# Optimization experiments

Hardware: AMD Instinct MI355X
Metric: run time of the kernel (lower is better)

## Reference

```python
import functools
import jax, jax.numpy as jnp
from jax import lax

D_MODEL = 1024
BATCH = 2
SEQ = 8192
DEPTH = 2
DEC_BATCH = 128
DEC_SEQ = 4
PAST_LEN = 16384

HEAD_DIM = 64
MIX_WIDTH = D_MODEL
MEM_HEADS = 4
MEM_WIDTH = MEM_HEADS * HEAD_DIM
MAIN_WIDTH = MIX_WIDTH - MEM_WIDTH
RWKV_HEADS = MAIN_WIDTH // HEAD_DIM
DECAY_LORA = 64
AAA_LORA = 64
GATE_LORA = 128
RWKV_COLS = 3 * MAIN_WIDTH + DECAY_LORA + AAA_LORA + GATE_LORA
A_IN_COLS = RWKV_COLS + MEM_WIDTH
SWA_Q_HEADS = MAIN_WIDTH // HEAD_DIM
SWA_KV_HEADS = 4
SWA_GROUP = SWA_Q_HEADS // SWA_KV_HEADS
KV_WIDTH = SWA_KV_HEADS * HEAD_DIM
WINDOW = 128
BLOCK = 128
N_MEM = 256
D_FF = 4 * D_MODEL
N_A = DEPTH // 2
N_B = DEPTH - N_A
ROPE_THETA = 10000.0
NORM_EPS = 1e-6
LNX_EPS = 6.4e-4
L2_EPS = 1e-12
ATTN_SCALE = HEAD_DIM ** -0.5


def rms_norm(x, g):
    xf = x.astype(jnp.float32)
    y = xf * lax.rsqrt(jnp.mean(xf * xf, axis=-1, keepdims=True) + NORM_EPS)
    return (y * g.astype(jnp.float32)).astype(x.dtype)


def rope(x, pos):
    half = HEAD_DIM // 2
    freqs = jnp.power(ROPE_THETA, -jnp.arange(half, dtype=jnp.float32) / half)
    ang = pos.astype(jnp.float32)[:, None] * freqs[None, :]
    cos, sin = jnp.cos(ang)[:, None, :], jnp.sin(ang)[:, None, :]
    xf = x.astype(jnp.float32)
    x1, x2 = xf[..., :half], xf[..., half:]
    return jnp.concatenate([x1 * cos - x2 * sin, x2 * cos + x1 * sin], axis=-1).astype(x.dtype)


def wkv_scan(r, w, k, v, a, b, S0):
    def step(S, inp):
        r_t, w_t, k_t, v_t, a_t, b_t = inp
        sa = jnp.einsum('bhij,bhj->bhi', S, a_t)
        S = S * w_t[:, :, None, :] + sa[..., None] * b_t[:, :, None, :] + v_t[..., None] * k_t[:, :, None, :]
        return S, jnp.einsum('bhij,bhj->bhi', S, r_t)
    xs = tuple(jnp.moveaxis(t, 1, 0) for t in (r, w, k, v, a, b))
    S, ys = lax.scan(step, S0, xs)
    return jnp.moveaxis(ys, 0, 1), S


def rwkv_time_mix(p, shift_prev, wkv_prev, mu, w_w2, w0, w_a2, a0, w_g2, k_k, k_a, r_k, lnx_w, lnx_b):
    B, T, _ = p.shape
    f32 = jnp.float32
    pf = p.astype(f32)
    prev = jnp.concatenate([shift_prev.astype(f32)[:, None], pf[:, :-1]], axis=1)
    ps = pf + (prev - pf) * mu.astype(f32)
    i1, i2, i3 = MAIN_WIDTH, 2 * MAIN_WIDTH, 3 * MAIN_WIDTH
    i4, i5 = i3 + DECAY_LORA, i3 + DECAY_LORA + AAA_LORA
    r, k, v, wd, ad, gd = jnp.split(ps, [i1, i2, i3, i4, i5], axis=-1)
    w_log = -jax.nn.softplus(-(w0.astype(f32) + jnp.tanh(wd) @ w_w2.astype(f32))) - 0.5
    decay = jnp.exp(-jnp.exp(w_log))
    a = jax.nn.sigmoid(a0.astype(f32) + ad @ w_a2.astype(f32))
    g = jax.nn.sigmoid(gd) @ w_g2.astype(f32)
    hs = lambda t: t.reshape(B, T, RWKV_HEADS, HEAD_DIM)
    kk = hs(k * k_k.astype(f32))
    kk = kk / jnp.maximum(jnp.linalg.norm(kk, axis=-1, keepdims=True), L2_EPS)
    k = k * (1.0 + (a - 1.0) * k_a.astype(f32))
    r_h, k_h, v_h, a_h = hs(r), hs(k), hs(v), hs(a)
    y, wkv = wkv_scan(r_h, hs(decay), k_h, v_h, -kk, kk * a_h, wkv_prev.astype(f32))
    mean = jnp.mean(y, axis=-1, keepdims=True)
    var = jnp.mean(jnp.square(y - mean), axis=-1, keepdims=True)
    y = ((y - mean) * lax.rsqrt(var + LNX_EPS)).reshape(B, T, MAIN_WIDTH) * lnx_w.astype(f32) + lnx_b.astype(f32)
    bonus = jnp.sum(r_h * k_h * r_k.astype(f32), axis=-1, keepdims=True) * v_h
    out = (y + bonus.reshape(B, T, MAIN_WIDTH)) * g
    return out.astype(p.dtype), p[:, -1], wkv.astype(wkv_prev.dtype)


def memory_kv(mem, g_norm, w_kv, g_knorm):
    B, M, _ = mem.shape
    kv = rms_norm(mem, g_norm) @ w_kv
    k = rms_norm(kv[..., :MEM_WIDTH].reshape(B, M, MEM_HEADS, HEAD_DIM), g_knorm)
    v = kv[..., MEM_WIDTH:].reshape(B, M, MEM_HEADS, HEAD_DIM)
    return k, v


def memory_attention(q, g_qnorm, mem_k, mem_v):
    B, T, _ = q.shape
    qh = rms_norm(q.reshape(B, T, MEM_HEADS, HEAD_DIM), g_qnorm)
    s = jnp.einsum('bthd,bmhd->bhtm', qh, mem_k, preferred_element_type=jnp.float32) * ATTN_SCALE
    p = jax.nn.softmax(s, axis=-1).astype(mem_v.dtype)
    return jnp.einsum('bhtm,bmhd->bthd', p, mem_v).reshape(B, T, MEM_WIDTH)


def sink_attention(q, k, v, mask, sinks):
    s = jnp.einsum('...qhgd,...khd->...hgqk', q, k, preferred_element_type=jnp.float32) * ATTN_SCALE
    s = jnp.where(mask[..., None, None, :, :], s, -jnp.inf)
    sink = sinks.astype(jnp.float32).reshape(SWA_KV_HEADS, SWA_GROUP, 1, 1)
    m = jnp.maximum(jnp.max(s, axis=-1, keepdims=True), sink)
    p = jnp.exp(s - m)
    p = p / (jnp.sum(p, axis=-1, keepdims=True) + jnp.exp(sink - m))
    return jnp.einsum('...hgqk,...khd->...qhgd', p.astype(v.dtype), v)


def swa_prompt_context(k, v):
    B, T = k.shape[:2]
    nb = T // BLOCK
    def band(t):
        tr = jnp.concatenate([jnp.zeros_like(t[:, :BLOCK]), t], axis=1)
        tr = tr.reshape(B, nb + 1, BLOCK, SWA_KV_HEADS, HEAD_DIM)
        return jnp.concatenate([tr[:, :-1], tr[:, 1:]], axis=2)
    kb, vb = band(k), band(v)
    blk = jnp.arange(nb)[:, None] * BLOCK
    qpos = blk + jnp.arange(BLOCK)[None, :]
    kpos = blk - BLOCK + jnp.arange(2 * BLOCK)[None, :]
    rel = qpos[:, :, None] - kpos[:, None, :]
    mask = (rel >= 0) & (rel < WINDOW) & (kpos[:, None, :] >= 0)
    def attend(q, sinks):
        qb = q.reshape(B, nb, BLOCK, SWA_KV_HEADS, SWA_GROUP, HEAD_DIM)
        return sink_attention(qb, kb, vb, mask, sinks).reshape(B, T, MAIN_WIDTH)
    win = min(WINDOW, T)
    return attend, k[:, T - win:], v[:, T - win:]


def swa_sample_context(k, v, k_buf, v_buf):
    B, T = k.shape[:2]
    W = k_buf.shape[1]
    kc = jnp.concatenate([k_buf.astype(k.dtype), k], axis=1)
    vc = jnp.concatenate([v_buf.astype(v.dtype), v], axis=1)
    qpos = PAST_LEN + jnp.arange(T)
    kpos = PAST_LEN - W + jnp.arange(W + T)
    rel = qpos[:, None] - kpos[None, :]
    mask = (rel >= 0) & (rel < WINDOW)
    def attend(q, sinks):
        qh = q.reshape(B, T, SWA_KV_HEADS, SWA_GROUP, HEAD_DIM)
        return sink_attention(qh, kc, vc, mask, sinks).reshape(B, T, MAIN_WIDTH)
    return attend, kc[:, T:], vc[:, T:]


def trunk(x, pos, mem_k, mem_v, shift0, wkv0, make_swa, *, norm_mix, norm_mlp, w_out, w_up, w_down,
          mem_qnorm, w_in_a, shift_mu, w_w2, w0, w_a2, a0, w_g2, k_k, k_a, r_k, lnx_w, lnx_b,
          w_in_b, swa_qnorm, sinks, kv_norm, w_kv, swa_knorm):
    B, T, _ = x.shape
    h = x
    new_shift, new_wkv = [], []
    attend = k_state = v_state = None
    for l in range(DEPTH):
        hn = rms_norm(h, norm_mix[l])
        if l < N_A:
            proj = hn @ w_in_a[l]
            main, sh, st = rwkv_time_mix(proj[..., :RWKV_COLS], shift0[l], wkv0[l], shift_mu[l], w_w2[l],
                                         w0[l], w_a2[l], a0[l], w_g2[l], k_k[l], k_a[l], r_k[l],
                                         lnx_w[l], lnx_b[l])
            new_shift.append(sh)
            new_wkv.append(st)
            q_mem = proj[..., RWKV_COLS:]
        else:
            j = l - N_A
            proj = hn @ w_in_b[j]
            q = rms_norm(proj[..., :MAIN_WIDTH].reshape(B, T, SWA_Q_HEADS, HEAD_DIM), swa_qnorm[j])
            main = attend(rope(q, pos), sinks[j])
            q_mem = proj[..., MAIN_WIDTH:]
        mem_o = memory_attention(q_mem, mem_qnorm[l], mem_k[l], mem_v[l])
        h = h + jnp.concatenate([main, mem_o], axis=-1) @ w_out[l]
        hn = rms_norm(h, norm_mlp[l])
        h = h + jnp.square(jax.nn.relu(hn @ w_up[l])) @ w_down[l]
        if l == N_A - 1:
            kv = rms_norm(h, kv_norm) @ w_kv
            k_sh = rope(rms_norm(kv[..., :KV_WIDTH].reshape(B, T, SWA_KV_HEADS, HEAD_DIM), swa_knorm), pos)
            v_sh = kv[..., KV_WIDTH:].reshape(B, T, SWA_KV_HEADS, HEAD_DIM)
            attend, k_state, v_state = make_swa(k_sh, v_sh)
    return h, jnp.stack(new_shift), jnp.stack(new_wkv), k_state, v_state


def setup_inputs(seed: int = 0) -> dict:
    key = jax.random.key(seed)
    ks = iter(jax.random.split(key, 48))
    def nrm(shape, scale=1.0):
        return jax.random.normal(next(ks), shape, jnp.float32) * scale
    def gain(shape):
        return 1.0 + nrm(shape, 0.05)
    def unif(shape, lo, hi):
        return jax.random.uniform(next(ks), shape, jnp.float32, lo, hi)
    win = min(WINDOW, PAST_LEN)
    return {
        "x_prompt": nrm((BATCH, SEQ, D_MODEL)),
        "x_sample": nrm((DEC_BATCH, DEC_SEQ, D_MODEL)),
        "state_rwkv_shift": nrm((N_A, DEC_BATCH, RWKV_COLS)),
        "state_rwkv_wkv": nrm((N_A, DEC_BATCH, RWKV_HEADS, HEAD_DIM, HEAD_DIM), 0.5),
        "cache_swa_k": nrm((DEC_BATCH, win, SWA_KV_HEADS, HEAD_DIM)),
        "cache_swa_v": nrm((DEC_BATCH, win, SWA_KV_HEADS, HEAD_DIM)),
        "cache_mem_k": nrm((DEPTH, DEC_BATCH, N_MEM, MEM_HEADS, HEAD_DIM)),
        "cache_mem_v": nrm((DEPTH, DEC_BATCH, N_MEM, MEM_HEADS, HEAD_DIM)),
        "mem_prompt": nrm((BATCH, N_MEM, D_MODEL)),
        "norm_mix": gain((DEPTH, D_MODEL)),
        "norm_mlp": gain((DEPTH, D_MODEL)),
        "w_out": nrm((DEPTH, MIX_WIDTH, D_MODEL), MIX_WIDTH ** -0.5),
        "w_up": nrm((DEPTH, D_MODEL, D_FF), D_MODEL ** -0.5),
        "w_down": nrm((DEPTH, D_FF, D_MODEL), D_FF ** -0.5),
        "mem_norm": gain((DEPTH, D_MODEL)),
        "w_mem_kv": nrm((DEPTH, D_MODEL, 2 * MEM_WIDTH), D_MODEL ** -0.5),
        "mem_qnorm": gain((DEPTH, HEAD_DIM)),
        "mem_knorm": gain((DEPTH, HEAD_DIM)),
        "w_in_a": nrm((N_A, D_MODEL, A_IN_COLS), D_MODEL ** -0.5),
        "shift_mu": unif((N_A, RWKV_COLS), 0.0, 1.0),
        "w_w2": nrm((N_A, DECAY_LORA, MAIN_WIDTH), 0.1),
        "w0": unif((N_A, MAIN_WIDTH), -6.5, -1.5),
        "w_a2": nrm((N_A, AAA_LORA, MAIN_WIDTH), AAA_LORA ** -0.5),
        "a0": nrm((N_A, MAIN_WIDTH), 0.1),
        "w_g2": nrm((N_A, GATE_LORA, MAIN_WIDTH), GATE_LORA ** -0.5),
        "k_k": 0.85 + nrm((N_A, MAIN_WIDTH), 0.05),
        "k_a": gain((N_A, MAIN_WIDTH)),
        "r_k": nrm((N_A, RWKV_HEADS, HEAD_DIM), 0.1),
        "lnx_w": gain((N_A, MAIN_WIDTH)),
        "lnx_b": nrm((N_A, MAIN_WIDTH), 0.02),
        "w_in_b": nrm((N_B, D_MODEL, MIX_WIDTH), D_MODEL ** -0.5),
        "swa_qnorm": gain((N_B, HEAD_DIM)),
        "sinks": nrm((N_B, SWA_Q_HEADS)),
# ... rest of the reference not shown
```

## Files before the change

### kernel.hip

```cpp
#include <hip/hip_runtime.h>
#include <cstdio>
#include <cstdint>
namespace pg8 {
#define PG8_LAS __attribute__((address_space(3)))
typedef unsigned short bf16_t;
typedef short bf16x8 __attribute__((ext_vector_type(8)));
typedef float f32x4 __attribute__((ext_vector_type(4)));
typedef unsigned u32x4 __attribute__((ext_vector_type(4)));
constexpr int BM = 256, BK = 64, HALF = 128, HTB = HALF * BK * 2  , STAGE_BYTES = 8 * HTB, NXCD = 8, WGM = 8;

__host__ __device__ __forceinline__ int lds_byte(int r, int c) { const int st = (r >> 4) * 2 + (c >> 5), rr = r & 15, cc = c & 31, ob = rr * 64 + cc * 2; return st * 1024 + (ob ^ (((ob >> 9) & 1) << 5)); }
__host__ __device__ __forceinline__ void stage_rc(int b, int& R, int& C) { const int st = b / 1024, sb = b % 1024, swz = sb ^ (((sb >> 9) & 1) << 5); R = (st >> 1) * 16 + swz / 64; C = (st & 1) * 32 + (swz % 64) / 2; }
__host__ __device__ __forceinline__ int perm32(int rho) { const int n = rho >> 4, i = rho & 15; return 8 * (i >> 2) + 4 * n + (i & 3); }

struct Unit { int pm, pn, kt0, nt; };
struct Gemm { const bf16_t* A; const bf16_t* Bt; int M, N, K; };

struct StaticOrder {
    int nM, nN, nwg, G, c, ntf;
    __host__ __device__ void init(int M, int N, int G_, int c_, int K_) { nM = M / BM; nN = N / BM; nwg = nM * nN; G = G_; c = c_; ntf = K_ / BK; }
    __host__ __device__ bool next(int i, Unit& u) const {
        const long L = (long)i * G + c; if (L >= nwg) return false;
        int wgid = (int)L; { const int q = nwg / NXCD, r = nwg % NXCD, xcd = wgid % NXCD, off = wgid / NXCD; wgid = (xcd < r ? xcd * (q + 1) : r * (q + 1) + (xcd - r) * q) + off; }
        const int nig = WGM * nN, gid = wgid / nig, fm = gid * WGM, gsz = (nM - fm) < WGM ? (nM - fm) : WGM;
// ... 799 lines not shown
        const float wdec = __expf(-__expf(-sp - 0.5f));
        const float a = fsigmoid(a0 + da);
        const float kkr = k * kkc; const float nrm = fmaxf(sqrtf(wave_sum(kkr * kkr)), 1e-12f); const float kk = kkr / nrm;
        const float kp = k * (1.0f + (a - 1.0f) * kac);
        const float asc = -kk, bsc = kk * a;
        const float bonus = wave_sum(r * kp * rkc);
        float sa = 0.f;
#pragma unroll
        for (int j = 0; j < 64; ++j) sa = fmaf(S[j], rdlane(asc, j), sa);
        const float vi = v;
        float y = 0.f;
#pragma unroll
        for (int j = 0; j < 64; ++j) { const float wj = rdlane(wdec, j), bj = rdlane(bsc, j), kj = rdlane(kp, j), rj = rdlane(r, j);
            S[j] = fmaf(S[j], wj, fmaf(sa, bj, vi * kj)); y = fmaf(S[j], rj, y); }
        const float mean = wave_sum(y) * (1.0f / 64.0f); const float dy = y - mean; const float var = wave_sum(dy * dy) * (1.0f / 64.0f);
        const float o = (dy * rsqrtf(var + 6.4e-4f) * lnw + lnb + bonus * vi) * gg;
        ((bf16*)(F.ws + WS_MIX))[(size_t)row * DM + col] = f2bf(o);
        asm volatile("" ::: "memory");
    }
    { GAS f32x4* sp = (GAS f32x4*)(F.out + O_SWKV + (((size_t)b * NH + h) * 64 + lane) * 64);
#pragma unroll
      for (int q = 0; q < 16; ++q) sp[q] = (f32x4){S[4 * q], S[4 * q + 1], S[4 * q + 2], S[4 * q + 3]}; }
    if (h == 0) { const bf16* lr = proj + (size_t)(RP + b * ST + ST - 1) * NCOLA; float* o = F.out + O_SSHIFT + (size_t)b * RWKV_COLS;
        for (int q = lane; q < RWKV_COLS; q += 64) o[q] = bf2f(lr[q]); }
}

__device__ __forceinline__ void rwkv_scan_chain(Frame& F, int bh, int w) {
    int lane_ = F.lane; asm volatile("" : "+v"(lane_)); const int lane = lane_, g = lane >> 4, c = lane & 15; const int b = bh / NH, h = bh % NH;
    f32x4 acc[4]; zero4(acc);
    const int vrow = 16 * w + c;
    auto recp = [&](int cc) -> unsigned char* { return F.ws + WS_REC + (size_t)((b * NH + h) * 128 + cc) * REC_BYTES; };
    constexpr int DPF = 4;
    bf16x8 pa[DPF][4][2]; v4u qa[DPF][2];
#define SCAN_LOAD(d, cc_) do { const unsigned char* rp_ = recp(cc_); \
        qa[d][0] = *(const GAS v4u*)(rp_ + REC_QS + (w * 64 + lane) * 32); qa[d][1] = *(const GAS v4u*)(rp_ + REC_QS + (w * 64 + lane) * 32 + 16); \
        _Pragma("unroll") for (int mt = 0; mt < 4; ++mt) _Pragma("unroll") for (int ks = 0; ks < 2; ++ks) pa[d][mt][ks] = *(const GAS bf16x8*)(rp_ + REC_PT + ((mt * 2 + ks) * 64 + lane) * 16); } while (0)
#pragma unroll
    for (int d = 0; d < DPF; ++d) SCAN_LOAD(d, d);
    for (int cc0 = 0; cc0 < 128; cc0 += DPF) {
#pragma unroll
        for (int d = 0; d < DPF; ++d) { const int cc = cc0 + d;
            unsigned char* sp_ = F.ws + WS_HB + (size_t)((b * NH + h) * 128 + cc) * 8192;
            v2u sb[4]; f32x4 nacc[4];
#pragma unroll
            for (int mt = 0; mt < 4; ++mt) sb[mt] = pack4(acc[mt]);
            nacc[0] = unpack4((v2u){qa[d][0].x, qa[d][0].y}); nacc[1] = unpack4((v2u){qa[d][0].z, qa[d][0].w}); nacc[2] = unpack4((v2u){qa[d][1].x, qa[d][1].y}); nacc[3] = unpack4((v2u){qa[d][1].z, qa[d][1].w});
#pragma unroll
            for (int mt = 0; mt < 4; ++mt) *(GAS v2u*)(sp_ + ((w * 2 + (mt >> 1)) * 64 + 16 * (2 * (mt & 1) + (g >> 1)) + c) * 16 + 8 * (g & 1)) = sb[mt];
            bf16x8 bf[2];
#pragma unroll
            for (int ks = 0; ks < 2; ++ks) { v4u t; t.x = sb[2 * ks].x; t.y = sb[2 * ks].y; t.z = sb[2 * ks + 1].x; t.w = sb[2 * ks + 1].y; bf[ks] = __builtin_bit_cast(bf16x8, t); }
#pragma unroll
            for (int mt = 0; mt < 4; ++mt) { nacc[mt] = mfma16(pa[d][mt][0], bf[0], nacc[mt]); nacc[mt] = mfma16(pa[d][mt][1], bf[1], nacc[mt]); acc[mt] = nacc[mt]; }
            if (cc + DPF < 128) SCAN_LOAD(d, cc + DPF);
        }
    }
#undef SCAN_LOAD
    float* o = F.out + O_PWKV + (((size_t)b * NH + h) * 64 + vrow) * 64;
#pragma unroll
    for (int mt = 0; mt < 4; ++mt) *(GAS f32x4*)(o + 16 * mt + 4 * g) = acc[mt];
}

__device__ __forceinline__ void rwkv_yout_item(Frame& F, int item) {
    int lane_ = F.lane; asm volatile("" : "+v"(lane_)); const int lane = lane_, g = lane >> 4, c = lane & 15; const int unit = item >> 2, w = item & 3;
    const int chunk = unit / NH, h = unit % NH, row0 = chunk * 64; const bool first = (chunk & 127) == 0;
    const unsigned char* rec = F.ws + WS_REC + (size_t)rec_index(chunk, h) * REC_BYTES; const unsigned char* srec = F.ws + WS_HB + (size_t)rec_index(chunk, h) * 8192;
    const bf16* proj = (const bf16*)(F.ws + WS_PROJ);
    f32x4 y[4], gt[4]; zero4(gt);
    { const v4u y01 = *(const GAS v4u*)(rec + REC_YL + (w * 64 + lane) * 32), y23 = *(const GAS v4u*)(rec + REC_YL + (w * 64 + lane) * 32 + 16);
      y[0] = unpack4((v2u){y01.x, y01.y}); y[1] = unpack4((v2u){y01.z, y01.w}); y[2] = unpack4((v2u){y23.x, y23.y}); y[3] = unpack4((v2u){y23.z, y23.w}); }
#pragma unroll
    for (int ks = 0; ks < 2; ++ks) { const bf16x8 a = *(const GAS bf16x8*)(rec + REC_RY + ((w * 2 + ks) * 64 + lane) * 16);
#pragma unroll
        for (int n = 0; n < 4; ++n) y[n] = mfma16(a, *(const GAS bf16x8*)(srec + ((n * 2 + ks) * 64 + lane) * 16), y[n]); }
    { const int t = 16 * w + c; const bf16* cr = proj + (size_t)(row0 + t) * NCOLA; const bf16* pr = (first && t == 0) ? nullptr : cr - NCOLA; const bf16* Wg2 = (const bf16*)(F.ws + WS_WG2);
#pragma unroll
      for (int ks = 0; ks < 4; ++ks) { const int l0 = 32 * ks + 8 * g; float x[8]; load_shift8(cr + 2432 + l0, pr ? pr + 2432 + l0 : nullptr, F.in[I_MU] + 2432 + l0, x);
#pragma unroll
          for (int i = 0; i < 8; ++i) x[i] = fsigmoid(x[i]);
          const bf16x8 ag = pack_frag(x);
#pragma unroll
          for (int n = 0; n < 4; ++n) gt[n] = mfma16(ag, *(const GAS bf16x8*)(Wg2 + (size_t)(h * 64 + 16 * n + c) * 128 + l0), gt[n]); } }
    float mean[4], rstd[4];
#pragma unroll
    for (int reg = 0; reg < 4; ++reg) { float s = (y[0][reg] + y[1][reg]) + (y[2][reg] + y[3][reg]); s = sum16(s); mean[reg] = s * (1.0f / 64.0f);
        float q = 0.f;
#pragma unroll
        for (int n = 0; n < 4; ++n) { const float d = y[n][reg] - mean[reg]; q += d * d; }
        q = sum16(q); rstd[reg] = rsqrtf(q * (1.0f / 64.0f) + 6.4e-4f); }
    bf16* mix = (bf16*)(F.ws + WS_MIX);
#pragma unroll
    for (int n = 0; n < 4; ++n) { const int col = h * 64 + 16 * n + c; const float lnw = F.in[I_LNW][col], lnb = F.in[I_LNB][col];
        const f32x4 bv = unpack4(*(const GAS v2u*)(rec + REC_BV + ((w * 64 + lane) * 4 + n) * 8));
#pragma unroll
        for (int reg = 0; reg < 4; ++reg) { const float o = ((y[n][reg] - mean[reg]) * rstd[reg] * lnw + lnb + bv[reg]) * gt[n][reg];
            mix[(size_t)(row0 + 16 * w + 4 * g + reg) * DM + col] = f2bf(o); } }
}

__device__ __forceinline__ int crow32(int r, int hi) { return (r & 3) + 8 * (r >> 2) + 4 * hi; }
template <bool MASKED, int GB>
__device__ __forceinline__ void flash32(const bf16x8 (&qf)[4], const bf16* Kp, int kstr, const bf16* VTp, int vstr, int kb_lo, int nblk, int qpos, float m0, float l0,
                                        f32x16& o0, f32x16& o1, float& lsum, int lane) {
    const int r32 = lane & 31, hh = lane >> 5;
    float m = m0, l = hh == 0 ? l0 : 0.f;
#pragma unroll
    for (int r = 0; r < 16; ++r) { o0[r] = 0.f; o1[r] = 0.f; }
    for (int b0 = 0; b0 < nblk; b0 += GB) {
        bf16x8 kf[GB][4]; v2u vf[GB][2][2][2];
#pragma unroll
        for (int i = 0; i < GB; ++i) if (b0 + i < nblk) { const int kb = kb_lo + 32 * (b0 + i);
#pragma unroll
            for (int ks = 0; ks < 4; ++ks) kf[i][ks] = *(const GAS bf16x8*)(Kp + (size_t)(kb + r32) * kstr + 16 * ks + 8 * hh);
#pragma unroll
            for (int s2 = 0; s2 < 2; ++s2)
#pragma unroll
                for (int dt = 0; dt < 2; ++dt) { const bf16* vp = VTp + (size_t)(32 * dt + r32) * vstr + kb + 16 * s2 + 4 * hh; vf[i][s2][dt][0] = *(const GAS v2u*)vp; vf[i][s2][dt][1] = *(const GAS v2u*)(vp + 8); } }
#pragma unroll
        for (int i = 0; i < GB; ++i) if (b0 + i < nblk) { const int kb = kb_lo + 32 * (b0 + i);
            f32x16 s;
#pragma unroll
            for (int r = 0; r < 16; ++r) s[r] = 0.f;
#pragma unroll
            for (int ks = 0; ks < 4; ++ks) s = mfma32(kf[i][ks], qf[ks], s);
            if (MASKED) {
#pragma unroll
                for (int r = 0; r < 16; ++r) { const int rel = qpos - (kb + crow32(r, hh)); if (rel < 0 || rel >= 128) s[r] = -1e30f; } }
            float bm = s[0];
#pragma unroll
            for (int r = 1; r < 16; ++r) bm = fmaxf(bm, s[r]);
            bm = max_x32(bm);
            const float mn = fmaxf(m, bm), alpha = __builtin_amdgcn_exp2f(m - mn); m = mn;
            float ps = 0.f;
#pragma unroll
            for (int r = 0; r < 16; ++r) { s[r] = __builtin_amdgcn_exp2f(s[r] - mn); ps += s[r]; }
            l = l * alpha + ps;
#pragma unroll
            for (int r = 0; r < 16; ++r) { o0[r] *= alpha; o1[r] *= alpha; }
#pragma unroll
            for (int s2 = 0; s2 < 2; ++s2) {
                v4u pw; pw.x = cvt_pk_bf16(s[8 * s2], s[8 * s2 + 1]); pw.y = cvt_pk_bf16(s[8 * s2 + 2], s[8 * s2 + 3]); pw.z = cvt_pk_bf16(s[8 * s2 + 4], s[8 * s2 + 5]); pw.w = cvt_pk_bf16(s[8 * s2 + 6], s[8 * s2 + 7]);
                const bf16x8 pb = __builtin_bit_cast(bf16x8, pw);
                { v4u aw; aw.x = vf[i][s2][0][0].x; aw.y = vf[i][s2][0][0].y; aw.z = vf[i][s2][0][1].x; aw.w = vf[i][s2][0][1].y; o0 = mfma32(__builtin_bit_cast(bf16x8, aw), pb, o0); }
                { v4u aw; aw.x = vf[i][s2][1][0].x; aw.y = vf[i][s2][1][0].y; aw.z = vf[i][s2][1][1].x; aw.w = vf[i][s2][1][1].y; o1 = mfma32(__builtin_bit_cast(bf16x8, aw), pb, o1); } }
        }
    }
    lsum = add_x32(l);
}
__device__ __forceinline__ void flash_store(bf16* dst  , int rstride, const f32x16& o0, const f32x16& o1, float lsum, int lane) {
    const int r32 = lane & 31, hh = lane >> 5; const float inv = 1.0f / lsum; bf16* p = dst + (size_t)r32 * rstride + 4 * hh;
#pragma unroll
    for (int k = 0; k < 4; ++k) { *(GAS v2u*)(p + 8 * k) = pack4((f32x4){o0[4 * k] * inv, o0[4 * k + 1] * inv, o0[4 * k + 2] * inv, o0[4 * k + 3] * inv});
        *(GAS v2u*)(p + 32 + 8 * k) = pack4((f32x4){o1[4 * k] * inv, o1[4 * k + 1] * inv, o1[4 * k + 2] * inv, o1[4 * k + 3] * inv}); }
}
__device__ __forceinline__ void memattn_prompt_task(Frame& F, int layer, int task) {
    int lane_ = F.lane; asm volatile("" : "+v"(lane_)); const int lane = lane_, r32 = lane & 31, hh = lane >> 5; const int hm = task & 3, qt = task >> 2;
    const int row = qt * 32 + r32, b = (qt * 32) >> 13;
    bf16x8 qf[4];
    if (layer == 0) { const bf16* qp = (const bf16*)(F.ws + WS_PROJ) + (size_t)row * NCOLA + RWKV_COLS + hm * 64; const float* gn = F.in[I_MQN];
        float x[4][8]; float ss = 0.f;
#pragma unroll
        for (int ks = 0; ks < 4; ++ks) { const v4u w = *(const GAS v4u*)(qp + 16 * ks + 8 * hh); const unsigned ww[4] = {w.x, w.y, w.z, w.w};
#pragma unroll
            for (int i = 0; i < 4; ++i) { x[ks][2 * i] = bflo(ww[i]); x[ks][2 * i + 1] = bfhi(ww[i]); ss += x[ks][2 * i] * x[ks][2 * i] + x[ks][2 * i + 1] * x[ks][2 * i + 1]; } }
        ss = add_x32(ss); const float rs = rsqrtf(ss * (1.0f / 64.0f) + 1e-6f) * C2Q;
#pragma unroll
        for (int ks = 0; ks < 4; ++ks) {
#pragma unroll
            for (int i = 0; i < 8; ++i) x[ks][i] *= rs * gn[16 * ks + 8 * hh + i];
            qf[ks] = pack_frag(x[ks]); }
    } else { const bf16* qp = (const bf16*)(F.ws + WS_Q1) + (size_t)row * DM + 768 + hm * 64;
#pragma unroll
        for (int ks = 0; ks < 4; ++ks) qf[ks] = *(const GAS bf16x8*)(qp + 16 * ks + 8 * hh); }
    const bf16* Kp = (const bf16*)(F.ws + WS_MK) + (size_t)((layer * 2 + b) * 4 + hm) * 256 * 64;
    const bf16* VTp = (const bf16*)(F.ws + WS_MVT) + (size_t)((layer * 2 + b) * 4 + hm) * 64 * 256;
    f32x16 o0, o1; float ls;
    flash32<false, 4>(qf, Kp, 64, VTp, 256, 0, 8, 0, -1e30f, 0.f, o0, o1, ls, lane);
    flash_store((bf16*)(F.ws + WS_MIX) + (size_t)(qt * 32) * DM + 768 + hm * 64, DM, o0, o1, ls, lane);
}
__device__ __forceinline__ void swa_prompt_task(Frame& F, int task) {
    int lane_ = F.lane; asm volatile("" : "+v"(lane_)); const int lane = lane_, r32 = lane & 31, hh = lane >> 5; const int hq = task % NH, qt = task / NH;
    const int b = qt >> 8, tq = (qt & 255) * 32, row = qt * 32 + r32, kvh = hq / 3;
    const bf16* qp = (const bf16*)(F.ws + WS_Q1) + (size_t)row * DM + hq * 64;
    bf16x8 qf[4];
#pragma unroll
    for (int ks = 0; ks < 4; ++ks) qf[ks] = *(const GAS bf16x8*)(qp + 16 * ks + 8 * hh);
    const bf16* Kp = (const bf16*)(F.ws + WS_K1) + (size_t)(b * T) * 256 + kvh * 64;
    const bf16* VTp = (const bf16*)(F.ws + WS_VT1) + (size_t)(b * 4 + kvh) * 64 * T;
    const int kb_lo = tq >= 128 ? tq - 128 : 0, nblk = (tq - kb_lo) / 32 + 1;
    const float sink = F.in[I_SINKS][hq] * LOG2E;
    f32x16 o0, o1; float ls;
    flash32<true, 3>(qf, Kp, 256, VTp, T, kb_lo, nblk, tq + r32, sink, 1.0f, o0, o1, ls, lane);
    flash_store((bf16*)(F.ws + WS_MIX) + (size_t)(qt * 32) * DM + hq * 64, DM, o0, o1, ls, lane);
}
template <int NQ, bool WINDOW>
__device__ __forceinline__ void small_attn(const LAS float* ql, LAS float* sc, int NKP, const float* k1, const float* v1, int kst1, int nk1, const bf16* k2, const bf16* v2, int kst2, int nk2,
                                           const float* sinkg  , bf16* out0, int ostride_q, int lane) {
    const int sub = lane >> 4, dq = lane & 15, nk = nk1 + nk2;
    f32x4 qv[NQ];
#pragma unroll
    for (int qi = 0; qi < NQ; ++qi) qv[qi] = *(const LAS f32x4*)(ql + qi * 64 + 4 * dq);
    constexpr int KBAT = NQ > 4 ? 4 : 8;
    for (int kg0 = 0; kg0 < nk1; kg0 += 4 * KBAT) { f32x4 kv[KBAT];
#pragma unroll
        for (int u = 0; u < KBAT; ++u) kv[u] = *(const GAS f32x4*)(k1 + (size_t)(kg0 + 4 * u + sub) * kst1 + 4 * dq);
#pragma unroll
        for (int u = 0; u < KBAT; ++u) { const int key = kg0 + 4 * u + sub;
#pragma unroll
            for (int qi = 0; qi < NQ; ++qi) { const f32x4 p = qv[qi] * kv[u]; const float s = sum16((p[0] + p[1]) + (p[2] + p[3])); if (dq == 0) sc[qi * NKP + key] = s; } } }
    for (int kg = nk1; kg < nk; kg += 4) { const int key = kg + sub; const f32x4 kv = unpack4(*(const GAS v2u*)(k2 + (size_t)(key - nk1) * kst2 + 4 * dq));
#pragma unroll
        for (int qi = 0; qi < NQ; ++qi) { const f32x4 p = qv[qi] * kv; const float s = sum16((p[0] + p[1]) + (p[2] + p[3])); if (dq == 0) sc[qi * NKP + key] = s; } }
    LDS_WAIT(); asm volatile("" ::: "memory");
#pragma unroll
    for (int qi = 0; qi < NQ; ++qi) { float sv[5]; const float sk_ = sinkg ? sinkg[qi >> 2] * LOG2E : -1e30f; float mx = sk_;
#pragma unroll
        for (int t = 0; t < 5; ++t) { const int key = lane + 64 * t; float s = -1e30f; if (key < nk) { s = sc[qi * NKP + key]; if (WINDOW) { const int i = qi & 3; if (key < i + 1 || key > 128 + i) s = -1e30f; } } sv[t] = s; mx = fmaxf(mx, s); }
        mx = wave_max(mx); float sum = 0.f;
#pragma unroll
        for (int t = 0; t < 5; ++t) { sv[t] = __builtin_amdgcn_exp2f(sv[t] - mx); sum += sv[t]; }
        sum = wave_sum(sum) + (sinkg ? __builtin_amdgcn_exp2f(sk_ - mx) : 0.f); const float inv = 1.0f / sum;
#pragma unroll
        for (int t = 0; t < 5; ++t) { const int key = lane + 64 * t; if (key < nk) sc[qi * NKP + key] = sv[t] * inv; } }
    LDS_WAIT(); asm volatile("" ::: "memory");
    f32x4 acc[NQ];
#pragma unroll
    for (int qi = 0; qi < NQ; ++qi) acc[qi] = (f32x4){0.f, 0.f, 0.f, 0.f};
    for (int kg0 = 0; kg0 < nk1; kg0 += 4 * KBAT) { f32x4 vv[KBAT];
#pragma unroll
        for (int u = 0; u < KBAT; ++u) vv[u] = *(const GAS f32x4*)(v1 + (size_t)(kg0 + 4 * u + sub) * kst1 + 4 * dq);
#pragma unroll
        for (int u = 0; u < KBAT; ++u) { const int key = kg0 + 4 * u + sub;
#pragma unroll
            for (int qi = 0; qi < NQ; ++qi) acc[qi] += vv[u] * sc[qi * NKP + key]; } }
    for (int kg = nk1; kg < nk; kg += 4) { const int key = kg + sub; const f32x4 vv = unpack4(*(const GAS v2u*)(v2 + (size_t)(key - nk1) * kst2 + 4 * dq));
#pragma unroll
        for (int qi = 0; qi < NQ; ++qi) acc[qi] += vv * sc[qi * NKP + key]; }
#pragma unroll
    for (int qi = 0; qi < NQ; ++qi) { f32x4 a = acc[qi];
#pragma unroll
        for (int e = 0; e < 4; ++e) { a[e] = add_x16(a[e]); a[e] = add_x32(a[e]); }
        if (sub == 0) *(GAS v2u*)(out0 + (size_t)(qi & 3) * ostride_q + (qi >> 2) * 64 + 4 * dq) = pack4(a); }
    LDS_WAIT(); asm volatile("" ::: "memory");
}
__device__ __forceinline__ void memattn_sample_task(Frame& F, int layer, int task, LAS float* wl  ) {
    int lane_ = F.lane; asm volatile("" : "+v"(lane_)); const int lane = lane_, b = task >> 2, hm = task & 3; LAS float* ql = wl; LAS float* sc = wl + 12 * 64;
#pragma unroll
    for (int i = 0; i < 4; ++i) { const int row = RP + b * ST + i; float x;
        if (layer == 0) { x = bf2f(((const bf16*)(F.ws + WS_PROJ))[(size_t)row * NCOLA + RWKV_COLS + hm * 64 + lane]); const float ss = wave_sum(x * x); x *= rsqrtf(ss * (1.0f / 64.0f) + 1e-6f) * C2Q * F.in[I_MQN][lane]; }
        else x = bf2f(((const bf16*)(F.ws + WS_Q1))[(size_t)row * DM + 768 + hm * 64 + lane]);
        ql[i * 64 + lane] = x; }
    LDS_WAIT(); asm volatile("" ::: "memory");
    const float* k1 = F.in[I_CMK] + (((size_t)layer * SB + b) * NMEM * 4 + hm) * 64; const float* v1 = F.in[I_CMV] + (((size_t)layer * SB + b) * NMEM * 4 + hm) * 64;
    small_attn<4, false>(ql, sc, 264, k1, v1, 256, 256, nullptr, nullptr, 0, 0, nullptr, (bf16*)(F.ws + WS_MIX) + (size_t)(RP + b * ST) * DM + 768 + hm * 64, DM, lane);
}
__device__ __forceinline__ void swa_sample_task(Frame& F, int task, LAS float* wl) {
    int lane_ = F.lane; asm volatile("" : "+v"(lane_)); const int lane = lane_, b = task >> 2, kvh = task & 3; LAS float* ql = wl; LAS float* sc = wl + 12 * 64;
#pragma unroll
    for (int qi = 0; qi < 12; ++qi) { const int i = qi & 3, gq = qi >> 2, hq = kvh * 3 + gq; const int row = RP + b * ST + i;
        ql[qi * 64 + lane] = bf2f(((const bf16*)(F.ws + WS_Q1))[(size_t)row * DM + hq * 64 + lane]); }
    LDS_WAIT(); asm volatile("" ::: "memory");
    const float* k1 = F.in[I_CSK] + ((size_t)b * 128 * 4 + kvh) * 64; const float* v1 = F.in[I_CSV] + ((size_t)b * 128 * 4 + kvh) * 64;
    const bf16* k2 = (const bf16*)(F.ws + WS_K1) + (size_t)(RP + b * ST) * 256 + kvh * 64; const bf16* v2 = (const bf16*)(F.ws + WS_V1) + (size_t)(RP + b * ST) * 256 + kvh * 64;
    small_attn<12, true>(ql, sc, 136, k1, v1, 256, 128, k2, v2, 256, 4, F.in[I_SINKS] + kvh * 3, (bf16*)(F.ws + WS_MIX) + (size_t)(RP + b * ST) * DM + kvh * 3 * 64, DM, lane);
}

constexpr int N_PHASES = 13;
template <int PM> __global__ void __launch_bounds__(NWAVES * 64, 2) yoco_fwd(Args args) {
    extern __shared__ __attribute__((aligned(16))) unsigned char lds[];
    Frame F;
    F.lds = (LAS unsigned char*)lds; F.lds_g = lds;
    F.wave = __builtin_amdgcn_readfirstlane((int)threadIdx.x >> 6); F.lane = mk_lane(); F.tid = F.wave * 64 + F.lane;
    F.G = gridDim.x; { const int bx = blockIdx.x; F.vcu = (F.G % 8 == 0) ? (bx % 8) * (F.G / 8) + bx / 8 : bx; }
    F.in = args.in; F.out = args.out; F.ws = args.ws; F.ctl = (gu32*)(args.ws + WS_CTL);
    for (int u = F.tid; u < (LDS_BYTES - LDSCTL_OFF) / 4; u += NWAVES * 64) ((LAS unsigned*)(F.lds + LDSCTL_OFF))[u] = 0u;
    __syncthreads();
    const int lo = args.ph_lo, hi = args.ph_hi;
    XcdBarrier bar; bar.wave0 = F.wave == 0; bar.bar = (unsigned*)(F.ctl + CW_BAR); bar.x = 0; bar.st = nullptr;
    bar = xcd_barrier_post((unsigned*)(F.ctl + CW_BAR), (volatile LAS unsigned*)(F.lds + MISC_OFF) + 8, F.wave == 0);
#define IN(k) (((PM >> (k)) & 1) && lo <= (k) && (k) < hi)
#ifndef MK_DUP
#define MK_DUP -1
#endif
#define PH_REP(k) ((MK_DUP == (k)) ? 2 : 1)
#define SEAM(k) do { if (IN(k) && IN((k) + 1)) xcd_barrier(bar); } while (0)
    const int gw = F.vcu * NWAVES + F.wave, NGW = F.G * NWAVES;
#define SSQ ((float*)(F.ws + WS_SSQ))
#define HB ((bf16*)(F.ws + WS_HB))
#define MIX ((bf16*)(F.ws + WS_MIX))
#define HH ((bf16*)(F.ws + WS_H))
#define PHASE_BEGIN() do { int z_ = 0; unsigned char* ws_ = args.ws; float* out_ = args.out; asm volatile("" : "+s"(z_), "+s"(ws_), "+s"(out_)); F.in = args.in + z_; F.ws = ws_; F.out = out_; \
                           F.lane = mk_lane(); F.tid = F.wave * 64 + F.lane; } while (0)

    if (IN(0)) for (int rep_ = 0; rep_ < PH_REP(0); ++rep_) { PHASE_BEGIN(); p0_prologue(F); } SEAM(0);

    if (IN(1)) for (int rep_ = 0; rep_ < PH_REP(1); ++rep_) { PHASE_BEGIN();
        { pg8::Gemm g{HB, (const bf16*)(F.ws + WS_WA), R, NCOLA, DM}; pg8::StaticOrder S; S.init(R, NCOLA, F.G, (int)blockIdx.x, DM);
          pg8::EpiScaleBf16<0> E{(bf16*)(F.ws + WS_PROJ), NCOLA, SSQ};
          pg8::gemm_phase<pg8::EpiScaleBf16<0>, pg8::StaticOrder, true, true>(F.lds + RING_OFF, g, S, E, F.wave, F.lane); }
#ifndef NO_MEMKV
        { pg8::Gemm g{(const bf16*)(F.ws + WS_MB), (const bf16*)(F.ws + WS_WM), 512, 1024, DM}; pg8::StaticOrder S; S.init(512, 1024, F.G, (int)blockIdx.x, DM);
          pg8::EpiMemKV E{F.ws, F.out, F.in[I_MKN]};
          pg8::gemm_phase<pg8::EpiMemKV, pg8::StaticOrder, true, true>(F.lds + RING_OFF, g, S, E, F.wave, F.lane); }
#endif
    } SEAM(1);

    if (IN(2)) for (int rep_ = 0; rep_ < ((MK_DUP == 2 || (MK_DUP >= 20 && MK_DUP < 30)) ? 2 : 1); ++rep_) { PHASE_BEGIN();
        const int half = F.wave >> 2; const int gw = F.vcu * NWAVES + F.wave, NGW = F.G * NWAVES;
        LAS unsigned char* hb = F.lds + half * PREP_HALF; LAS float* wtot = (LAS float*)(F.lds + WTOT_OFF + half * 1024);
        const int slim = (rep_ == 1 && MK_DUP == 21) ? 3 : (rep_ == 1 && MK_DUP == 22) ? 5 : 99;
        if (!(rep_ == 1 && MK_DUP == 20)) { LAS unsigned char* prow = F.lds + WTOT_OFF + 2048 + half * 512; PrepPf pf; if (F.vcu < NUNIT / 2) prep_issue(F, 2 * F.vcu + half, pf);
            for (int pi = F.vcu; pi < NUNIT / 2; pi += F.G) rwkv_prep_unit(F, 2 * pi + half, hb, wtot, prow, pf, pi + F.G < NUNIT / 2, 2 * (pi + F.G) + half, slim); }
        if (!(rep_ == 1 && (MK_DUP == 21 || MK_DUP == 22))) for (int t = gw; t < SB * NH + 2; t += NGW) {
            if (t < SB * NH) rwkv_sample_task(F, t);
            else { const int b = t - SB * NH; const bf16* lr = (const bf16*)(F.ws + WS_PROJ) + (size_t)(b * T + T - 1) * NCOLA; float* o = F.out + O_PSHIFT + (size_t)b * RWKV_COLS;
                for (int q = F.lane; q < RWKV_COLS; q += 64) o[q] = bf2f(lr[q]); } }
    } SEAM(2);

    if (IN(3)) for (int rep_ = 0; rep_ < ((MK_DUP == 30 || MK_DUP == 31) ? 2 : 1); ++rep_) { PHASE_BEGIN();
        const int nscan = NB * NH * 4;
        if (F.vcu < nscan) { if (F.wave == 0 && (rep_ == 0 || MK_DUP == 31)) rwkv_scan_chain(F, F.vcu >> 2, F.vcu & 3); }
        else if (rep_ == 0 || MK_DUP == 30) { const int ow = (F.vcu - nscan) * NWAVES + F.wave, NOW = (F.G - nscan) * NWAVES; LAS float* wl = (LAS float*)(F.lds + F.wave * 12288);
            for (int t = ow; t < 2048 + 512; t += NOW) { if (t < 2048) memattn_prompt_task(F, 0, t); else memattn_sample_task(F, 0, t - 2048, wl); } }
    } SEAM(3);

    if (IN(4)) for (int rep_ = 0; rep_ < PH_REP(4); ++rep_) { PHASE_BEGIN(); for (int it = gw; it < NUNIT * 4; it += NGW) rwkv_yout_item(F, it); } SEAM(4);

    if (IN(5)) for (int rep_ = 0; rep_ < PH_REP(5); ++rep_) { PHASE_BEGIN(); pg8::Gemm g{MIX, (const bf16*)(F.ws + WS_WOUT), R, DM, DM}; pg8::TailOrder S; S.init(F.G, (int)blockIdx.x, DM, S_K1);
        pg8::EpiResid E{F.in[I_XP], F.in[I_XS], RP, nullptr, HB, SSQ, (float*)(F.ws + WS_SLAB), S_K1};
        pg8::gemm_phase<pg8::EpiResid, pg8::TailOrder, true, true>(F.lds + RING_OFF, g, S, E, F.wave, F.lane); } SEAM(5);
    if (IN(6)) for (int rep_ = 0; rep_ < PH_REP(6); ++rep_) { PHASE_BEGIN(); finalize_sample(F, F.in[I_XS], S_K1, false); xcd_barrier(bar);
        pg8::Gemm g{HB, (const bf16*)(F.ws + WS_WUP), R, FF, DM}; pg8::StaticOrder S; S.init(R, FF, F.G, (int)blockIdx.x, DM);
        pg8::EpiScaleBf16<1> E{HH, FF, SSQ};
        pg8::gemm_phase<pg8::EpiScaleBf16<1>, pg8::StaticOrder, true, true>(F.lds + RING_OFF, g, S, E, F.wave, F.lane); } SEAM(6);
    if (IN(7)) { PHASE_BEGIN(); pg8::Gemm g{HH, (const bf16*)(F.ws + WS_WDN), R, DM, FF}; pg8::TailOrder S; S.init(F.G, (int)blockIdx.x, FF, S_K4);
        pg8::EpiResid E{nullptr, nullptr, RP, nullptr, HB, SSQ, (float*)(F.ws + WS_SLAB), S_K4, HB};
        pg8::gemm_phase<pg8::EpiResid, pg8::TailOrder, true, true>(F.lds + RING_OFF, g, S, E, F.wave, F.lane); } SEAM(7);

    if (IN(8)) for (int rep_ = 0; rep_ < PH_REP(8); ++rep_) { PHASE_BEGIN(); finalize_sample(F, nullptr, S_K4, false); xcd_barrier(bar);
        pg8::Gemm g{HB, (const bf16*)(F.ws + WS_WB), R, NCOLB, DM}; pg8::StaticOrder S; S.init(R, NCOLB, F.G, (int)blockIdx.x, DM);
        pg8::EpiL1 E{F.ws, F.out, F.in[I_QN], F.in[I_MQN] + 64, F.in[I_KN]};
        pg8::gemm_phase<pg8::EpiL1, pg8::StaticOrder, true, true>(F.lds + RING_OFF, g, S, E, F.wave, F.lane); } SEAM(8);

    if (IN(9)) for (int rep_ = 0; rep_ < PH_REP(9); ++rep_) { PHASE_BEGIN(); LAS float* wl = (LAS float*)(F.lds + F.wave * 12288);
        for (int t = gw; t < 6144 + 2048 + 512 + 512; t += NGW) {
            if (t < 6144) swa_prompt_task(F, t); else if (t < 8192) memattn_prompt_task(F, 1, t - 6144);
            else if (t < 8704) swa_sample_task(F, t - 8192, wl); else memattn_sample_task(F, 1, t - 8704, wl); }
    } SEAM(9);

    if (IN(10)) for (int rep_ = 0; rep_ < PH_REP(10); ++rep_) { PHASE_BEGIN(); pg8::Gemm g{MIX, (const bf16*)(F.ws + WS_WOUT) + (size_t)DM * DM, R, DM, DM}; pg8::TailOrder S; S.init(F.G, (int)blockIdx.x, DM, S_K1);
        pg8::EpiResid E{nullptr, nullptr, RP, nullptr, HB, SSQ, (float*)(F.ws + WS_SLAB), S_K1, HB};
        pg8::gemm_phase<pg8::EpiResid, pg8::TailOrder, true, true>(F.lds + RING_OFF, g, S, E, F.wave, F.lane); } SEAM(10);
    if (IN(11)) for (int rep_ = 0; rep_ < PH_REP(11); ++rep_) { PHASE_BEGIN(); finalize_sample(F, nullptr, S_K1, false); xcd_barrier(bar);
        pg8::Gemm g{HB, (const bf16*)(F.ws + WS_WUP) + (size_t)DM * FF, R, FF, DM}; pg8::StaticOrder S; S.init(R, FF, F.G, (int)blockIdx.x, DM);
        pg8::EpiScaleBf16<1> E{HH, FF, SSQ};
        pg8::gemm_phase<pg8::EpiScaleBf16<1>, pg8::StaticOrder, true, true>(F.lds + RING_OFF, g, S, E, F.wave, F.lane); } SEAM(11);
    if (IN(12)) for (int rep_ = 0; rep_ < PH_REP(12); ++rep_) { PHASE_BEGIN(); pg8::Gemm g{HH, (const bf16*)(F.ws + WS_WDN) + (size_t)DM * FF, R, DM, FF}; pg8::TailOrder S; S.init(F.G, (int)blockIdx.x, FF, S_K4);
        pg8::EpiResid E{nullptr, nullptr, RP, F.out + O_Y, nullptr, nullptr, (float*)(F.ws + WS_SLAB), S_K4, HB};
        pg8::gemm_phase<pg8::EpiResid, pg8::TailOrder, true, true>(F.lds + RING_OFF, g, S, E, F.wave, F.lane);
        xcd_barrier(bar); finalize_sample(F, nullptr, S_K4, true); }
#undef IN
#undef SEAM
#undef SSQ
#undef HB
#undef MIX
#undef HH
#undef PHASE_BEGIN
}

template <int PM> static void launch_pm(int grid, hipStream_t stream, const Args& a) { hipLaunchKernelGGL(yoco_fwd<PM>, dim3(grid), dim3(NWAVES * 64), LDS_BYTES, stream, a); }
template <int PM> static bool set_lds() { return hipFuncSetAttribute((const void*)yoco_fwd<PM>, hipFuncAttributeMaxDynamicSharedMemorySize, LDS_BYTES) == hipSuccess; }
extern "C" void kernel_launch(void* const* d_in, const int* in_sizes, int n_in, void* d_out, int out_size, void* d_ws, size_t ws_size, hipStream_t stream) {
    static int grid = 0;
    if (grid == 0) {
        if (n_in != N_IN || (size_t)out_size != O_END || ws_size < WS_END) { fprintf(stderr, "kernel_launch: unexpected shapes (n_in %d, out %d, ws %zu < %zu)\n", n_in, out_size, ws_size, (size_t)WS_END); grid = -1; return; }
        int dev = 0, cus = 0;
        if (hipGetDevice(&dev) != hipSuccess || hipDeviceGetAttribute(&cus, hipDeviceAttributeMultiprocessorCount, dev) != hipSuccess) { grid = -1; return; }
        bool ok = true;
#if MK_ONE_LAUNCH
        ok = set_lds<0x1fff>();
#else
        ok = set_lds<1>() && set_lds<2>() && set_lds<4>() && set_lds<8>() && set_lds<16>() && set_lds<32>() && set_lds<64>() && set_lds<128>() && set_lds<256>() && set_lds<512>() && set_lds<1024>() && set_lds<2048>() && set_lds<4096>();
#endif
        if (!ok) { grid = -1; return; }
        (void)hipGetLastError();
        grid = cus;
    }
    if (grid < 0) return;
    (void)hipMemsetAsync((char*)d_ws + WS_CTL, 0, CTL_ZERO_BYTES, stream);
    Args a{};
    for (int i = 0; i < N_IN; ++i) a.in[i] = (const float*)d_in[i];
    a.out = (float*)d_out; a.ws = (unsigned char*)d_ws;
#if MK_ONE_LAUNCH
    a.ph_lo = 0; a.ph_hi = N_PHASES; launch_pm<0x1fff>(grid, stream, a);
#else
#define LP(p) a.ph_lo = (p); a.ph_hi = (p) + 1; launch_pm<(1 << (p))>(grid, stream, a);
    LP(0) LP(1) LP(2) LP(3) LP(4) LP(5) LP(6) LP(7) LP(8) LP(9) LP(10) LP(11) LP(12)
#undef LP
#endif
}
```

Measured before the change: 1.493 ms.

## Stage attention K/V tiles in LDS and share across waves and grouped query heads

Prompt memory-attention and sliding-window attention move from per-wave tasks that read K/V straight from global memory to per-workgroup units. Each unit stages a 256- or 384-key K/V tile into padded LDS, then every wave reads from it. The SWA unit also handles all three query heads of one KV head, so the staged K/V is reused three times. This trades global/L2 traffic for workgroup barriers, coarser units (only 256 per phase, which may underfill the grid), and LDS staging overhead.

Result: faster. 1.441 ms (-3.5%).

```diff
diff --git a/kernel.hip b/kernel.hip
--- a/kernel.hip
+++ b/kernel.hip
@@ -975,9 +975,56 @@
     for (int k = 0; k < 4; ++k) { *(GAS v2u*)(p + 8 * k) = pack4((f32x4){o0[4 * k] * inv, o0[4 * k + 1] * inv, o0[4 * k + 2] * inv, o0[4 * k + 3] * inv});
         *(GAS v2u*)(p + 32 + 8 * k) = pack4((f32x4){o1[4 * k] * inv, o1[4 * k + 1] * inv, o1[4 * k + 2] * inv, o1[4 * k + 3] * inv}); }
 }
-__device__ __forceinline__ void memattn_prompt_task(Frame& F, int layer, int task) {
-    int lane_ = F.lane; asm volatile("" : "+v"(lane_)); const int lane = lane_, r32 = lane & 31, hh = lane >> 5; const int hm = task & 3, qt = task >> 2;
-    const int row = qt * 32 + r32, b = (qt * 32) >> 13;
+constexpr int KL_STR = 144;
+template <bool MASKED>
+__device__ __forceinline__ void flash32_lds(const bf16x8 (&qf)[4], const LAS unsigned char* Kl, const LAS unsigned char* Vl, int vstr, int lk_lo, int nblk, int kpos_lo, int qpos, float m0, float l0,
+                                            f32x16& o0, f32x16& o1, float& lsum, int lane) {
+    const int r32 = lane & 31, hh = lane >> 5;
+    float m = m0, l = hh == 0 ? l0 : 0.f;
+#pragma unroll
+    for (int r = 0; r < 16; ++r) { o0[r] = 0.f; o1[r] = 0.f; }
+    for (int blk = 0; blk < nblk; ++blk) { const int lk = lk_lo + 32 * blk;
+        f32x16 s;
+#pragma unroll
+        for (int r = 0; r < 16; ++r) s[r] = 0.f;
+#pragma unroll
+        for (int ks = 0; ks < 4; ++ks) s = mfma32(*(const LAS bf16x8*)(Kl + (lk + r32) * KL_STR + (16 * ks + 8 * hh) * 2), qf[ks], s);
+        if (MASKED) {
+#pragma unroll
+            for (int r = 0; r < 16; ++r) { const int rel = qpos - (kpos_lo + 32 * blk + crow32(r, hh)); if (rel < 0 || rel >= 128) s[r] = -1e30f; } }
+        float bm = s[0];
+#pragma unroll
+        for (int r = 1; r < 16; ++r) bm = fmaxf(bm, s[r]);
+        bm = max_x32(bm);
+        const float mn = fmaxf(m, bm), alpha = __builtin_amdgcn_exp2f(m - mn); m = mn;
+        float ps = 0.f;
+#pragma unroll
+        for (int r = 0; r < 16; ++r) { s[r] = __builtin_amdgcn_exp2f(s[r] - mn); ps += s[r]; }
+        l = l * alpha + ps;
+#pragma unroll
+        for (int r = 0; r < 16; ++r) { o0[r] *= alpha; o1[r] *= alpha; }
+#pragma unroll
+        for (int s2 = 0; s2 < 2; ++s2) {
+            v4u pw; pw.x = cvt_pk_bf16(s[8 * s2], s[8 * s2 + 1]); pw.y = cvt_pk_bf16(s[8 * s2 + 2], s[8 * s2 + 3]); pw.z = cvt_pk_bf16(s[8 * s2 + 4], s[8 * s2 + 5]); pw.w = cvt_pk_bf16(s[8 * s2 + 6], s[8 * s2 + 7]);
+            const bf16x8 pb = __builtin_bit_cast(bf16x8, pw);
+#pragma unroll
+            for (int dt = 0; dt < 2; ++dt) { const LAS unsigned char* vp = Vl + (32 * dt + r32) * vstr + (lk + 16 * s2 + 4 * hh) * 2;
+                const v2u a0 = *(const LAS v2u*)vp, a1 = *(const LAS v2u*)(vp + 16); v4u aw; aw.x = a0.x; aw.y = a0.y; aw.z = a1.x; aw.w = a1.y;
+                if (dt == 0) o0 = mfma32(__builtin_bit_cast(bf16x8, aw), pb, o0); else o1 = mfma32(__builtin_bit_cast(bf16x8, aw), pb, o1); } }
+    }
+    lsum = add_x32(l);
+}
+__device__ __forceinline__ void stage_kv(LAS unsigned char* Kl, LAS unsigned char* Vl, int vstr, const bf16* Kg, int kstr, const bf16* VTg, int vstr_g, int nkeys, int tid) {
+    for (int id = tid; id < nkeys * 8; id += NWAVES * 64) { const int key = id >> 3, ch = id & 7; *(LAS v4u*)(Kl + key * KL_STR + ch * 16) = *(const GAS v4u*)(Kg + (size_t)key * kstr + ch * 8); }
+    const int cpr = nkeys >> 3;
+    for (int id = tid; id < 64 * cpr; id += NWAVES * 64) { const int d = id / cpr, ch = id % cpr; *(LAS v4u*)(Vl + d * vstr + ch * 16) = *(const GAS v4u*)(VTg + (size_t)d * vstr_g + ch * 8); }
+}
+__device__ __forceinline__ void memattn_prompt_unit(Frame& F, int layer, int unit) {
+    int lane_ = F.lane; asm volatile("" : "+v"(lane_)); const int lane = lane_, r32 = lane & 31, hh = lane >> 5;
+    const int b = unit >> 7, hm = (unit >> 5) & 3, qblk = unit & 31; const int row = b * T + qblk * 256 + F.wave * 32 + r32;
+    LAS unsigned char* Kl = F.lds; LAS unsigned char* Vl = F.lds + 256 * KL_STR; constexpr int VSTR = 256 * 2 + 16;
+    __syncthreads();
+    stage_kv(Kl, Vl, VSTR, (const bf16*)(F.ws + WS_MK) + (size_t)((layer * 2 + b) * 4 + hm) * 256 * 64, 64, (const bf16*)(F.ws + WS_MVT) + (size_t)((layer * 2 + b) * 4 + hm) * 64 * 256, 256, 256, F.wave * 64 + lane);
     bf16x8 qf[4];
     if (layer == 0) { const bf16* qp = (const bf16*)(F.ws + WS_PROJ) + (size_t)row * NCOLA + RWKV_COLS + hm * 64; const float* gn = F.in[I_MQN];
         float x[4][8]; float ss = 0.f;
@@ -994,26 +1041,30 @@
     } else { const bf16* qp = (const bf16*)(F.ws + WS_Q1) + (size_t)row * DM + 768 + hm * 64;
 #pragma unroll
         for (int ks = 0; ks < 4; ++ks) qf[ks] = *(const GAS bf16x8*)(qp + 16 * ks + 8 * hh); }
-    const bf16* Kp = (const bf16*)(F.ws + WS_MK) + (size_t)((layer * 2 + b) * 4 + hm) * 256 * 64;
-    const bf16* VTp = (const bf16*)(F.ws + WS_MVT) + (size_t)((layer * 2 + b) * 4 + hm) * 64 * 256;
+    __syncthreads();
     f32x16 o0, o1; float ls;
-    flash32<false, 4>(qf, Kp, 64, VTp, 256, 0, 8, 0, -1e30f, 0.f, o0, o1, ls, lane);
-    flash_store((bf16*)(F.ws + WS_MIX) + (size_t)(qt * 32) * DM + 768 + hm * 64, DM, o0, o1, ls, lane);
-}
-__device__ __forceinline__ void swa_prompt_task(Frame& F, int task) {
-    int lane_ = F.lane; asm volatile("" : "+v"(lane_)); const int lane = lane_, r32 = lane & 31, hh = lane >> 5; const int hq = task % NH, qt = task / NH;
-    const int b = qt >> 8, tq = (qt & 255) * 32, row = qt * 32 + r32, kvh = hq / 3;
-    const bf16* qp = (const bf16*)(F.ws + WS_Q1) + (size_t)row * DM + hq * 64;
-    bf16x8 qf[4];
-#pragma unroll
-    for (int ks = 0; ks < 4; ++ks) qf[ks] = *(const GAS bf16x8*)(qp + 16 * ks + 8 * hh);
-    const bf16* Kp = (const bf16*)(F.ws + WS_K1) + (size_t)(b * T) * 256 + kvh * 64;
-    const bf16* VTp = (const bf16*)(F.ws + WS_VT1) + (size_t)(b * 4 + kvh) * 64 * T;
-    const int kb_lo = tq >= 128 ? tq - 128 : 0, nblk = (tq - kb_lo) / 32 + 1;
-    const float sink = F.in[I_SINKS][hq] * LOG2E;
-    f32x16 o0, o1; float ls;
-    flash32<true, 3>(qf, Kp, 256, VTp, T, kb_lo, nblk, tq + r32, sink, 1.0f, o0, o1, ls, lane);
-    flash_store((bf16*)(F.ws + WS_MIX) + (size_t)(qt * 32) * DM + hq * 64, DM, o0, o1, ls, lane);
+    flash32_lds<false>(qf, Kl, Vl, VSTR, 0, 8, 0, 0, -1e30f, 0.f, o0, o1, ls, lane);
+    flash_store((bf16*)(F.ws + WS_MIX) + (size_t)(b * T + qblk * 256 + F.wave * 32) * DM + 768 + hm * 64, DM, o0, o1, ls, lane);
+}
+__device__ __forceinline__ void swa_prompt_unit(Frame& F, int unit) {
+    int lane_ = F.lane; asm volatile("" : "+v"(lane_)); const int lane = lane_, r32 = lane & 31, hh = lane >> 5;
+    const int b = unit >> 7, kvh = (unit >> 5) & 3, qblk = unit & 31, q0 = qblk * 256, kb0 = q0 >= 128 ? q0 - 128 : 0, nkeys = q0 + 256 - kb0;
+    LAS unsigned char* Kl = F.lds; LAS unsigned char* Vl = F.lds + 384 * KL_STR; constexpr int VSTR = 384 * 2 + 16;
+    __syncthreads();
+    stage_kv(Kl, Vl, VSTR, (const bf16*)(F.ws + WS_K1) + (size_t)(b * T + kb0) * 256 + kvh * 64, 256, (const bf16*)(F.ws + WS_VT1) + (size_t)(b * 4 + kvh) * 64 * T + kb0, T, nkeys, F.wave * 64 + lane);
+    const int tq = q0 + F.wave * 32, row = b * T + tq + r32;
+    bf16x8 qf[3][4];
+#pragma unroll
+    for (int gq = 0; gq < 3; ++gq) { const bf16* qp = (const bf16*)(F.ws + WS_Q1) + (size_t)row * DM + (kvh * 3 + gq) * 64;
+#pragma unroll
+        for (int ks = 0; ks < 4; ++ks) qf[gq][ks] = *(const GAS bf16x8*)(qp + 16 * ks + 8 * hh); }
+    __syncthreads();
+    const int kp_lo = tq >= 128 ? tq - 128 : 0, nblk = (tq - kp_lo) / 32 + 1;
+#pragma unroll
+    for (int gq = 0; gq < 3; ++gq) { const int hq = kvh * 3 + gq; const float sink = F.in[I_SINKS][hq] * LOG2E;
+        f32x16 o0, o1; float ls;
+        flash32_lds<true>(qf[gq], Kl, Vl, VSTR, kp_lo - kb0, nblk, kp_lo, tq + r32, sink, 1.0f, o0, o1, ls, lane);
+        flash_store((bf16*)(F.ws + WS_MIX) + (size_t)(b * T + tq) * DM + hq * 64, DM, o0, o1, ls, lane); }
 }
 template <int NQ, bool WINDOW>
 __device__ __forceinline__ void small_attn(const LAS float* ql, LAS float* sc, int NKP, const float* k1, const float* v1, int kst1, int nk1, const bf16* k2, const bf16* v2, int kst2, int nk2,
@@ -1142,8 +1193,11 @@
     if (IN(3)) for (int rep_ = 0; rep_ < ((MK_DUP == 30 || MK_DUP == 31) ? 2 : 1); ++rep_) { PHASE_BEGIN();
         const int nscan = NB * NH * 4;
         if (F.vcu < nscan) { if (F.wave == 0 && (rep_ == 0 || MK_DUP == 31)) rwkv_scan_chain(F, F.vcu >> 2, F.vcu & 3); }
-        else if (rep_ == 0 || MK_DUP == 30) { const int ow = (F.vcu - nscan) * NWAVES + F.wave, NOW = (F.G - nscan) * NWAVES; LAS float* wl = (LAS float*)(F.lds + F.wave * 12288);
-            for (int t = ow; t < 2048 + 512; t += NOW) { if (t < 2048) memattn_prompt_task(F, 0, t); else memattn_sample_task(F, 0, t - 2048, wl); } }
+        else if (rep_ == 0 || MK_DUP == 30) { LAS float* wl = (LAS float*)(F.lds + F.wave * 12288);
+            for (int u = F.vcu - nscan; u < 256; u += F.G - nscan) memattn_prompt_unit(F, 0, u);
+            __syncthreads();
+            const int ow = (F.vcu - nscan) * NWAVES + F.wave, NOW = (F.G - nscan) * NWAVES;
+            for (int t = ow; t < 512; t += NOW) memattn_sample_task(F, 0, t, wl); }
     } SEAM(3);
 
     if (IN(4)) for (int rep_ = 0; rep_ < PH_REP(4); ++rep_) { PHASE_BEGIN(); for (int it = gw; it < NUNIT * 4; it += NGW) rwkv_yout_item(F, it); } SEAM(4);
@@ -1164,10 +1218,11 @@
         pg8::EpiL1 E{F.ws, F.out, F.in[I_QN], F.in[I_MQN] + 64, F.in[I_KN]};
         pg8::gemm_phase<pg8::EpiL1, pg8::StaticOrder, true, true>(F.lds + RING_OFF, g, S, E, F.wave, F.lane); } SEAM(8);
 
-    if (IN(9)) for (int rep_ = 0; rep_ < PH_REP(9); ++rep_) { PHASE_BEGIN(); LAS float* wl = (LAS float*)(F.lds + F.wave * 12288);
-        for (int t = gw; t < 6144 + 2048 + 512 + 512; t += NGW) {
-            if (t < 6144) swa_prompt_task(F, t); else if (t < 8192) memattn_prompt_task(F, 1, t - 6144);
-            else if (t < 8704) swa_sample_task(F, t - 8192, wl); else memattn_sample_task(F, 1, t - 8704, wl); }
+    if (IN(9)) for (int rep_ = 0; rep_ < PH_REP(9); ++rep_) { PHASE_BEGIN(); LAS float* wl = (LAS float*)(F.lds + F.wave * 12288); const int gw = F.vcu * NWAVES + F.wave, NGW = F.G * NWAVES;
+        for (int u = F.vcu; u < 256; u += F.G) swa_prompt_unit(F, u);
+        for (int u = F.vcu; u < 256; u += F.G) memattn_prompt_unit(F, 1, u);
+        __syncthreads();
+        for (int t = gw; t < 512 + 512; t += NGW) { if (t < 512) swa_sample_task(F, t, wl); else memattn_sample_task(F, 1, t - 512, wl); }
     } SEAM(9);
 
     if (IN(10)) for (int rep_ = 0; rep_ < PH_REP(10); ++rep_) { PHASE_BEGIN(); pg8::Gemm g{MIX, (const bf16*)(F.ws + WS_WOUT) + (size_t)DM * DM, R, DM, DM}; pg8::TailOrder S; S.init(F.G, (int)blockIdx.x, DM, S_K1);
```
